# Optimization experiments

Measured on AMD Instinct MI355X. Metric: run time of the kernel, lower is better.

The kernel has to match this reference:

```python
"""Two layers of a hybrid autoregressive decoder trunk with parallel head groups.

Each layer (pre-RMSNorm everywhere, residual stream shared by all sub-layers):
  1. macaron half-step SwiGLU FFN:  x += 0.5 * FFN1(RMSNorm(x))
  2. parallel head-group token mixing from ONE combined input projection:
       - stick-breaking attention group (8 heads x 64, strictly causal, no softmax, no positions)
       - mLSTM matrix-memory group (4 heads x 128, exp input gate, sigmoid forget gate,
         running-max stabiliser, chunkwise-parallel form, short causal conv on q/k)
     head-group outputs concatenated -> ONE output projection, x += out
  3. cross-attention (4 heads, QK-norm, softmax) into 256 memory tokens mem
  4. macaron half-step SwiGLU FFN:  x += 0.5 * FFN2(RMSNorm(x))

Inputs:  x (BATCH, SEQ, D_MODEL) float32, mem (BATCH, 256, D_MODEL) float32,
         per-layer parameters stacked along a leading DEPTH axis.
Output:  (BATCH, SEQ, D_MODEL)
"""
import jax, jax.numpy as jnp
from jax import lax
import numpy as np

D_MODEL = 1024
BATCH = 8
SEQ = 2048
DEPTH = 2

MEM_LEN = 256
SB_HEADS = 8
SB_HEAD_DIM = 64
SB_WIDTH = SB_HEADS * SB_HEAD_DIM
SB_BLOCK = 128
ML_HEADS = 4
ML_HEAD_DIM = 128
ML_WIDTH = ML_HEADS * ML_HEAD_DIM
ML_CHUNK = 64
CONV_WIDTH = 4
MIX_WIDTH = SB_WIDTH + ML_WIDTH
N_IN = 3 * SB_WIDTH + 4 * ML_WIDTH + 2 * ML_HEADS
X_HEADS = 4
X_HEAD_DIM = D_MODEL // X_HEADS
D_FF = 2816
EPS = 1e-6


def rms_norm(x, g):
    xf = x.astype(jnp.float32)
    y = xf * lax.rsqrt(jnp.mean(xf * xf, axis=-1, keepdims=True) + EPS)
    return (y * g.astype(jnp.float32)).astype(x.dtype)


def swiglu(x, w_gate, w_up, w_down):
    return (jax.nn.silu(x @ w_gate) * (x @ w_up)) @ w_down


def split_heads(a, n_heads, head_dim):
    b, s, _ = a.shape
    return a.reshape(b, s, n_heads, head_dim).transpose(0, 2, 1, 3)


def merge_heads(a):
    b, h, s, d = a.shape
    return a.transpose(0, 2, 1, 3).reshape(b, s, h * d)


def causal_depthwise_conv(u, w, b):
    k_width = w.shape[0]
    s = u.shape[1]
    up = jnp.pad(u, ((0, 0), (k_width - 1, 0), (0, 0)))
    y = b
    for j in range(k_width):
        y = y + up[:, j:j + s] * w[j]
    return y


def stick_breaking_attention(q, k, v):
    """q,k,v (B,H,S,d). A[t,s] = beta[t,s] * prod_{s<j<t} (1 - beta[t,j]), s < t."""
    _, _, s_len, d = q.shape
    scale = d ** -0.5
    outs = []
    for blk in range(s_len // SB_BLOCK):
        q0 = blk * SB_BLOCK
        end = q0 + SB_BLOCK
        qb = q[:, :, q0:end].astype(jnp.float32)
        kb = k[:, :, :end].astype(jnp.float32)
        z = jnp.einsum('bhtd,bhsd->bhts', qb, kb) * scale
        t_idx = q0 + jnp.arange(SB_BLOCK)[:, None]
        s_idx = jnp.arange(end)[None, :]
        strict = s_idx < t_idx
        log_not = jnp.where(strict, jax.nn.log_sigmoid(-z), 0.0)
        later = lax.cumsum(log_not, axis=3, reverse=True) - log_not
        a = jnp.where(strict, jnp.exp(jax.nn.log_sigmoid(z) + later), 0.0)
        outs.append(jnp.einsum('bhts,bhsd->bhtd', a, v[:, :, :end].astype(jnp.float32)))
    return jnp.concatenate(outs, axis=2).astype(v.dtype)


def mlstm_chunkwise(q, k, v, i_pre, f_pre):
    """q,k,v (B,H,S,d); i_pre,f_pre (B,H,S). Stabilised mLSTM, chunkwise-parallel.
    C_t = f_t C_{t-1} + i_t k_t v_t^T, n_t = f_t n_{t-1} + i_t k_t,
    h_t = (q_t C_t) / max(|q_t . n_t|, 1), i_t = exp(i_pre), f_t = sigmoid(f_pre),
    all states carried divided by exp(m_t) with running max m_t."""
    b_sz, h_sz, s_len, d = q.shape
    n_chunks = s_len // ML_CHUNK
    qf = q.astype(jnp.float32) * (d ** -0.5)
    kf = k.astype(jnp.float32)
    vf = v.astype(jnp.float32)
    log_i = i_pre.astype(jnp.float32)
    log_f = jax.nn.log_sigmoid(f_pre.astype(jnp.float32))

    def to_chunks(a):
        return jnp.moveaxis(a.reshape(b_sz, h_sz, n_chunks, ML_CHUNK, *a.shape[3:]), 2, 0)

    causal = jnp.tril(jnp.ones((ML_CHUNK, ML_CHUNK), dtype=bool))

    def step(carry, xs):
        c_st, n_st, m_st = carry
        qc, kc, vc, li, lf = xs
        bcum = jnp.cumsum(lf, axis=-1)
        dmat = jnp.where(causal, bcum[..., :, None] - bcum[..., None, :] + li[..., None, :], -jnp.inf)
        inter = bcum + m_st[..., None]
        m_t = jnp.maximum(jnp.max(dmat, axis=-1), inter)
        w_intra = jnp.exp(dmat - m_t[..., None])
        w_inter = jnp.exp(inter - m_t)
        sc = jnp.einsum('bhtd,bhsd->bhts', qc, kc) * w_intra
        num = jnp.einsum('bhts,bhsd->bhtd', sc, vc) + w_inter[..., None] * jnp.einsum('bhtd,bhde->bhte', qc, c_st)
        den = jnp.sum(sc, axis=-1) + w_inter * jnp.einsum('bhtd,bhd->bht', qc, n_st)
        h = num / jnp.maximum(jnp.abs(den), jnp.exp(-m_t))[..., None]
        m_new = m_t[..., -1]
        w_state = jnp.exp(bcum[..., -1:] - bcum + li - m_new[..., None])
        decay = jnp.exp(bcum[..., -1] + m_st - m_new)
        c_new = decay[..., None, None] * c_st + jnp.einsum('bhs,bhsd,bhse->bhde', w_state, kc, vc)
        n_new = decay[..., None] * n_st + jnp.einsum('bhs,bhsd->bhd', w_state, kc)
        return (c_new, n_new, m_new), h

    init = (jnp.zeros((b_sz, h_sz, d, d), jnp.float32),
            jnp.zeros((b_sz, h_sz, d), jnp.float32),
            jnp.zeros((b_sz, h_sz), jnp.float32))
    xs = (to_chunks(qf), to_chunks(kf), to_chunks(vf), to_chunks(log_i), to_chunks(log_f))
    _, hs = lax.scan(step, init, xs)
    return jnp.moveaxis(hs, 0, 2).reshape(b_sz, h_sz, s_len, d).astype(q.dtype)


def memory_cross_attention(u, mem_n, w_xq, w_xk, w_xv, g_qnorm, g_knorm, w_xo):
    q = rms_norm(split_heads(u @ w_xq, X_HEADS, X_HEAD_DIM), g_qnorm)
    k = rms_norm(split_heads(mem_n @ w_xk, X_HEADS, X_HEAD_DIM), g_knorm)
    v = split_heads(mem_n @ w_xv, X_HEADS, X_HEAD_DIM)
    s = jnp.einsum('bhtd,bhmd->bhtm', q.astype(jnp.float32), k.astype(jnp.float32)) * (X_HEAD_DIM ** -0.5)
    p = jax.nn.softmax(s, axis=-1)
    o = jnp.einsum('bhtm,bhmd->bhtd', p, v.astype(jnp.float32)).astype(u.dtype)
    return merge_heads(o) @ w_xo


def hybrid_layer(x, mem, g_ff1, w_ff1_gate, w_ff1_up, w_ff1_down, g_mix, w_in, b_gate,
                 w_conv, b_conv, g_mlstm_head, w_out, g_xattn, g_mem, w_xq, w_xk, w_xv,
                 g_qnorm, g_knorm, w_xo, g_ff2, w_ff2_gate, w_ff2_up, w_ff2_down):
    x = x + 0.5 * swiglu(rms_norm(x, g_ff1), w_ff1_gate, w_ff1_up, w_ff1_down)

    u = rms_norm(x, g_mix)
    proj = u @ w_in
    sizes = (SB_WIDTH,) * 3 + (ML_WIDTH,) * 4 + (ML_HEADS, ML_HEADS)
    sb_q, sb_k, sb_v, ml_q, ml_k, ml_v, ml_o, ml_i, ml_f = jnp.split(
        proj, np.cumsum(sizes)[:-1].tolist(), axis=-1)

    sb = stick_breaking_attention(split_heads(sb_q, SB_HEADS, SB_HEAD_DIM),
                                  split_heads(sb_k, SB_HEADS, SB_HEAD_DIM),
                                  split_heads(sb_v, SB_HEADS, SB_HEAD_DIM))
    sb = merge_heads(sb)

    qk = jax.nn.silu(causal_depthwise_conv(jnp.concatenate([ml_q, ml_k], axis=-1), w_conv, b_conv))
    ml_qc, ml_kc = jnp.split(qk, 2, axis=-1)
    i_pre = (ml_i + b_gate[:ML_HEADS]).transpose(0, 2, 1)
    f_pre = (ml_f + b_gate[ML_HEADS:]).transpose(0, 2, 1)
    hm = mlstm_chunkwise(split_heads(ml_qc, ML_HEADS, ML_HEAD_DIM),
                         split_heads(ml_kc, ML_HEADS, ML_HEAD_DIM),
                         split_heads(ml_v, ML_HEADS, ML_HEAD_DIM), i_pre, f_pre)
    hm = rms_norm(hm, g_mlstm_head[:, None, :])
    ml = merge_heads(hm) * jax.nn.sigmoid(ml_o)

    x = x + jnp.concatenate([sb, ml], axis=-1) @ w_out

    x = x + memory_cross_attention(rms_norm(x, g_xattn), rms_norm(mem, g_mem),
                                   w_xq, w_xk, w_xv, g_qnorm, g_knorm, w_xo)

    x = x + 0.5 * swiglu(rms_norm(x, g_ff2), w_ff2_gate, w_ff2_up, w_ff2_down)
    return x


def setup_inputs(seed: int = 0) -> dict:
    key = jax.random.key(seed)
    ks = jax.random.split(key, 32)
    f32 = jnp.float32

    def w(k, shape, fan_in):
        return jax.random.normal(k, shape, f32) * (fan_in ** -0.5)

    def gain(k, shape):
        return 1.0 + 0.02 * jax.random.normal(k, shape, f32)

    L = DEPTH
    i_bias = 0.1 * jax.random.normal(ks[8], (L, ML_HEADS), f32)
    f_bias = 3.0 + 0.5 * jax.random.normal(ks[9], (L, ML_HEADS), f32)
    return {
        "x": jax.random.normal(ks[0], (BATCH, SEQ, D_MODEL), f32),
        "mem": jax.random.normal(ks[1], (BATCH, MEM_LEN, D_MODEL), f32),
        "g_ff1": gain(ks[2], (L, D_MODEL)),
        "w_ff1_gate": w(ks[3], (L, D_MODEL, D_FF), D_MODEL),
        "w_ff1_up": w(ks[4], (L, D_MODEL, D_FF), D_MODEL),
        "w_ff1_down": w(ks[5], (L, D_FF, D_MODEL), D_FF),
        "g_mix": gain(ks[6], (L, D_MODEL)),
        "w_in": w(ks[7], (L, D_MODEL, N_IN), D_MODEL),
        "b_gate": jnp.concatenate([i_bias, f_bias], axis=-1),
        "w_conv": w(ks[10], (L, CONV_WIDTH, 2 * ML_WIDTH), CONV_WIDTH),
        "b_conv": 0.02 * jax.random.normal(ks[11], (L, 2 * ML_WIDTH), f32),
        "g_mlstm_head": gain(ks[12], (L, ML_HEADS, ML_HEAD_DIM)),
        "w_out": w(ks[13], (L, MIX_WIDTH, D_MODEL), MIX_WIDTH),
        "g_xattn": gain(ks[14], (L, D_MODEL)),
        "g_mem": gain(ks[15], (L, D_MODEL)),
        "w_xq": w(ks[16], (L, D_MODEL, D_MODEL), D_MODEL),
        "w_xk": w(ks[17], (L, D_MODEL, D_MODEL), D_MODEL),
        "w_xv": w(ks[18], (L, D_MODEL, D_MODEL), D_MODEL),
        "g_qnorm": gain(ks[19], (L, X_HEAD_DIM)),
        "g_knorm": gain(ks[20], (L, X_HEAD_DIM)),
        "w_xo": w(ks[21], (L, D_MODEL, D_MODEL), D_MODEL),
        "g_ff2": gain(ks[22], (L, D_MODEL)),
        "w_ff2_gate": w(ks[23], (L, D_MODEL, D_FF), D_MODEL),
        "w_ff2_up": w(ks[24], (L, D_MODEL, D_FF), D_MODEL),
        "w_ff2_down": w(ks[25], (L, D_FF, D_MODEL), D_FF),
    }


def reference(x, mem, g_ff1, w_ff1_gate, w_ff1_up, w_ff1_down, g_mix, w_in, b_gate,
              w_conv, b_conv, g_mlstm_head, w_out, g_xattn, g_mem, w_xq, w_xk, w_xv,
              g_qnorm, g_knorm, w_xo, g_ff2, w_ff2_gate, w_ff2_up, w_ff2_down):
    for l in range(DEPTH):
        x = hybrid_layer(x, mem, g_ff1[l], w_ff1_gate[l], w_ff1_up[l], w_ff1_down[l],
                         g_mix[l], w_in[l], b_gate[l], w_conv[l], b_conv[l],
                         g_mlstm_head[l], w_out[l], g_xattn[l], g_mem[l], w_xq[l],
                         w_xk[l], w_xv[l], g_qnorm[l], g_knorm[l], w_xo[l], g_ff2[l],
                         w_ff2_gate[l], w_ff2_up[l], w_ff2_down[l])
    return x
```

## Files before the change

### kernel.hip

```cpp
#include <hip/hip_runtime.h>
#include <hip/hip_cooperative_groups.h>
#include <cstdio>
#include <cstdint>
namespace cg = cooperative_groups;

#ifndef MK_ONE
#define MK_ONE 1
#endif

#ifndef PH_MASK
#define PH_MASK 0x1ff
#endif
#define PH_ON(k) (((PH_MASK) >> (k)) & 1)
#define LAS __attribute__((address_space(3)))
typedef unsigned short bf16_t;
typedef short bf16x8 __attribute__((ext_vector_type(8)));
typedef float f32x4 __attribute__((ext_vector_type(4)));
typedef unsigned u32x4 __attribute__((ext_vector_type(4)));
typedef unsigned u32x2 __attribute__((ext_vector_type(2)));

constexpr int BATCH = 8, SEQ = 2048, D = 1024, M = BATCH * SEQ, FF = 2816, NGU = 2 * FF, NIN = 3592, NINP = 3584, MEML = 256, MM = BATCH * MEML;
constexpr float EPS = 1e-6f;
constexpr int NPH = 26;

constexpr size_t MiB = 1u << 20;
constexpr size_t WS_CTL = 0;
constexpr size_t WS_SS = 64 * 1024;
constexpr size_t WS_SSM = WS_SS + 2 * MiB;
constexpr size_t WS_GI = WS_SSM + 128 * 1024;
constexpr size_t WS_GF = WS_GI + 256 * 1024;
constexpr size_t WS_WG = WS_GF + 256 * 1024;
constexpr size_t WS_MLS = WS_WG + 64 * 1024;
constexpr size_t WS_WGB = WS_MLS + 16 * 1024;
constexpr size_t WS_W = 3 * MiB;
constexpr size_t W_GU1 = WS_W, W_D1 = W_GU1 + 11 * MiB, W_IN = W_D1 + 5 * MiB + 512 * 1024, W_OUT = W_IN + 7 * MiB, W_XQ = W_OUT + 2 * MiB, W_XO = W_XQ + 2 * MiB,
                 W_GU2 = W_XO + 2 * MiB, W_D2 = W_GU2 + 11 * MiB, W_END = W_D2 + 5 * MiB + 512 * 1024;
constexpr size_t WS_WKV = 49 * MiB;
constexpr size_t WS_XB = 57 * MiB;
constexpr size_t WS_BIG = 89 * MiB;
constexpr size_t WS_MIXO = 201 * MiB;
constexpr size_t WS_KV = 233 * MiB;
constexpr size_t WS_MEMB = 249 * MiB;
constexpr size_t WS_END = 254 * MiB;
static_assert(W_END == 49 * MiB, "weight map");

constexpr int RING_BYTES = 131072;
constexpr int XSCR_OFF = RING_BYTES;
constexpr int MISC_OFF = XSCR_OFF + 4096;
constexpr int RT_OFF = 139264;
constexpr int LDS_BYTES = 147456;

typedef float f32x2_t __attribute__((ext_vector_type(2)));
typedef __bf16 bf16x2_t __attribute__((ext_vector_type(2)));
__device__ __forceinline__ unsigned pk(float lo, float hi) { f32x2_t v = {lo, hi}; bf16x2_t b = __builtin_convertvector(v, bf16x2_t); return __builtin_bit_cast(unsigned, b); }
// ... 16 lines not shown
__device__ __forceinline__ u32x2 trd(const LAS bf16_t* p) { return __builtin_bit_cast(u32x2, __builtin_amdgcn_ds_read_tr16_b64_v4i16((LAS v4i16_t*)p)); }
__device__ __forceinline__ float rowscale(const float* ss, int row) {
    const f32x4 a = *(const f32x4*)(ss + (size_t)row * 4);
    return __builtin_amdgcn_rsqf(((a.x + a.y) + (a.z + a.w)) * (1.f / 1024.f) + EPS);
}
#define LDS_WAIT() asm volatile("s_waitcnt lgkmcnt(0)" ::: "memory")
#define WG_BAR() do { asm volatile("s_waitcnt vmcnt(0) lgkmcnt(0)" ::: "memory"); __builtin_amdgcn_s_barrier(); asm volatile("" ::: "memory"); } while (0)
#define LBAR() do { asm volatile("s_waitcnt lgkmcnt(0)" ::: "memory"); __builtin_amdgcn_s_barrier(); asm volatile("" ::: "memory"); } while (0)

namespace pg8 {
constexpr int BM = 256, BK = 64, HALF = 128, HTB = HALF * BK * 2, STAGE_BYTES = 8 * HTB, NXCD = 8, WGM = 8;
__host__ __device__ __forceinline__ int lds_byte(int r, int c) { const int st = (r >> 4) * 2 + (c >> 5), rr = r & 15, cc = c & 31, ob = rr * 64 + cc * 2; return st * 1024 + (ob ^ (((ob >> 9) & 1) << 5)); }
__host__ __device__ __forceinline__ void stage_rc(int b, int& R, int& C) { const int st = b / 1024, sb = b % 1024, swz = sb ^ (((sb >> 9) & 1) << 5); R = (st >> 1) * 16 + swz / 64; C = (st & 1) * 32 + (swz % 64) / 2; }
__host__ __device__ __forceinline__ int perm32(int rho) { const int n = rho >> 4, i = rho & 15; return 8 * (i >> 2) + 4 * n + (i & 3); }
struct Unit { int pm, pn; };
struct Gemm { const bf16_t* A; const bf16_t* Bt; int M, N, K; };
struct StaticOrder {
    int nM, nN, nwg, G, c;
    __host__ __device__ void init(int M_, int N_, int G_, int c_) { nM = M_ / BM; nN = N_ / BM; nwg = nM * nN; G = G_; c = c_; }
    __host__ __device__ bool next(int i, Unit& u) const {
        const long L = (long)i * G + c; if (L >= nwg) return false;
        int wgid = (int)L; { const int q = nwg / NXCD, r = nwg % NXCD, xcd = wgid % NXCD, off = wgid / NXCD; wgid = (xcd < r ? xcd * (q + 1) : r * (q + 1) + (xcd - r) * q) + off; }
        const int nig = WGM * nN, gid = wgid / nig, fm = gid * WGM, gsz = (nM - fm) < WGM ? (nM - fm) : WGM;
        u.pm = fm + ((wgid % nig) % gsz); u.pn = (wgid % nig) / gsz; return true;
    }
};
typedef f32x4 Acc[2][2][4][2];

struct RowTab { const LAS float* rt; int base_pm; };
__device__ __forceinline__ float rs_get(const RowTab& T, const float* ss, const Unit& u, int rl) {
    return T.rt[((u.pm - T.base_pm) & 7) * BM + rl];
// ... 3 lines not shown
    bf16_t* H; const float* ss;
    __device__ __forceinline__ void operator()(const Acc& acc, const Unit& u, int wr, int wc, int fr, int fq, const RowTab& T) const {
        const int row0 = u.pm * BM + wr * 64 + fr, col0 = u.pn * HALF + wc * 32 + 8 * fq;
#pragma unroll
        for (int ai = 0; ai < 2; ++ai)
#pragma unroll
            for (int m = 0; m < 4; ++m) {
                const int row = row0 + ai * HALF + m * 16; const float r = rs_get(T, ss, u, ai * HALF + wr * 64 + m * 16 + fr);
                const float rs_ = r * -1.4426950408889634f, r2 = r * r;
                float hv[8];
#pragma unroll
                for (int n = 0; n < 2; ++n)
#pragma unroll
                    for (int e = 0; e < 4; ++e) { const float g = acc[ai][0][m][n][e], up = acc[ai][1][m][n][e]; hv[4 * n + e] = (g * up) * (r2 * frcp(1.f + __builtin_amdgcn_exp2f(g * rs_))); }
                u32x4 w; w.x = pk(hv[0], hv[1]); w.y = pk(hv[2], hv[3]); w.z = pk(hv[4], hv[5]); w.w = pk(hv[6], hv[7]);
                *(u32x4*)(H + (size_t)row * FF + col0) = w;
            }
    }
};
template <bool IN_F32, bool OUT_F32>
struct EpiResid {
    static constexpr bool USE_RT = false, AFTER_DRAIN = false; static constexpr const float* ss = nullptr;
    const float* xin; float* xout; bf16_t* xb; float* ssout; float alpha; LAS float* P;
    __device__ __forceinline__ void operator()(const Acc& acc, const Unit& u, int wr, int wc, int fr, int fq, const RowTab& T) const {
        const int row0 = u.pm * BM + wr * 64 + fr, col0 = u.pn * BM + wc * 32 + 8 * fq;
#pragma unroll
        for (int ai = 0; ai < 2; ++ai) {
            u32x4 xh[4][2];
            if (!IN_F32) {
#pragma unroll
                for (int m = 0; m < 4; ++m)
// ... 39 lines not shown
        for (int ai = 0; ai < 2; ++ai)
#pragma unroll
            for (int m = 0; m < 4; ++m) {
                const int row = row0 + ai * HALF + m * 16; const float r = rs_get(T, ss, u, ai * HALF + wr * 64 + m * 16 + fr);
#pragma unroll
                for (int bj = 0; bj < 2; ++bj) {
                    const f32x4 a = acc[ai][bj][m][0] * r, b = acc[ai][bj][m][1] * r;
                    u32x4 w; w.x = pk(a.x, a.y); w.y = pk(a.z, a.w); w.z = pk(b.x, b.y); w.w = pk(b.z, b.w);
                    *(u32x4*)(O + (size_t)row * ldc + col0 + bj * HALF) = w;
                }
            }
    }
};
struct EpiHeadNorm {
    static constexpr bool USE_RT = true, AFTER_DRAIN = false;
    bf16_t* O; int ldc; const float* ss; const float* gain0; const float* gain1; LAS float* P;
    __device__ __forceinline__ void operator()(const Acc& acc, const Unit& u, int wr, int wc, int fr, int fq, const RowTab& T) const {
        const int row0 = u.pm * BM + wr * 64 + fr, col0 = u.pn * BM + wc * 32 + 8 * fq;
        const bool normed = ((u.pn >> 2) & 1) == 0; const float* gain = (u.pn >= 8) ? gain1 : gain0;
        float rs[2][4];
#pragma unroll
        for (int ai = 0; ai < 2; ++ai)
#pragma unroll
            for (int m = 0; m < 4; ++m) {
                const float r = rs_get(T, ss, u, ai * HALF + wr * 64 + m * 16 + fr); rs[ai][m] = r; float sq = 0.f;
#pragma unroll
                for (int bj = 0; bj < 2; ++bj)
#pragma unroll
                    for (int n = 0; n < 2; ++n) { const f32x4 v = acc[ai][bj][m][n] * r; sq += (v.x * v.x + v.y * v.y) + (v.z * v.z + v.w * v.w); }
                sq += __shfl_xor(sq, 16); sq += __shfl_xor(sq, 32);
                if (fq == 0) P[(ai * HALF + wr * 64 + m * 16 + fr) * 4 + wc] = sq;
// ... 3 lines not shown
#pragma unroll
        for (int bj = 0; bj < 2; ++bj)
#pragma unroll
            for (int n = 0; n < 2; ++n) g[bj][n] = normed ? *(const f32x4*)(gain + bj * HALF + wc * 32 + 8 * fq + 4 * n) : (f32x4){1.f, 1.f, 1.f, 1.f};
#pragma unroll
        for (int ai = 0; ai < 2; ++ai)
#pragma unroll
            for (int m = 0; m < 4; ++m) {
                const int rl = ai * HALF + wr * 64 + m * 16 + fr; const f32x4 p = *(const LAS f32x4*)(P + rl * 4);
                const float tot = (p.x + p.y) + (p.z + p.w); const float rn = rs[ai][m] * (normed ? __builtin_amdgcn_rsqf(tot * (1.f / 256.f) + EPS) : 1.f);
                const int row = row0 + ai * HALF + m * 16;
#pragma unroll
                for (int bj = 0; bj < 2; ++bj) {
                    const f32x4 a = acc[ai][bj][m][0] * rn * g[bj][0], b = acc[ai][bj][m][1] * rn * g[bj][1];
                    u32x4 w; w.x = pk(a.x, a.y); w.y = pk(a.z, a.w); w.z = pk(b.x, b.y); w.w = pk(b.z, b.w);
                    *(u32x4*)(O + (size_t)row * ldc + col0 + bj * HALF) = w;
                }
            }
    }
};

template <class Epi>
__device__ __forceinline__ void gemm_phase(LAS unsigned char* lds, const Gemm g, const StaticOrder& S, const Epi& E) {
    int tid = threadIdx.x; asm volatile("" : "+v"(tid));
    const int wid = __builtin_amdgcn_readfirstlane(tid >> 6), lane = tid & 63, wr = wid >> 2, wc = wid & 3, fr = lane & 15, fq = lane >> 4;
    const int K = g.K, nt = K / BK;
    unsigned voffA[2], voffB[2];
#pragma unroll
    for (int i = 0; i < 2; ++i) { int R, C; stage_rc(tid * 16 + i * 8192, R, C); const int Rb = (R & ~31) + perm32(R & 31);
        voffA[i] = (unsigned)(R * K + C) * 2u; voffB[i] = (unsigned)(Rb * K + C) * 2u; }
    const size_t kstep = (size_t)(BK * 2);
// ... 19 lines not shown
    f32x4 rtv[4];
    if constexpr (Epi::USE_RT) {
#pragma unroll
        for (int j = 0; j < 4; ++j) { const int row = T.base_pm * BM + tid + 512 * j; rtv[j] = (row < g.M) ? *(const f32x4*)(E.ss + (size_t)row * 4) : (f32x4){1.f, 1.f, 1.f, 1.f}; }
    }
    Acc acc;
#pragma unroll
    for (int a = 0; a < 2; ++a)
#pragma unroll
        for (int b = 0; b < 2; ++b)
#pragma unroll
            for (int m = 0; m < 4; ++m)
#pragma unroll
                for (int n = 0; n < 2; ++n) acc[a][b][m][n] = (f32x4){0.f, 0.f, 0.f, 0.f};
    bf16x8 At[4][2], B0[2][2], B1[2][2];
    const char* cA = (const char*)g.A + (size_t)cur.pm * tstep; const char* cB = (const char*)g.Bt + (size_t)cur.pn * tstep;
    PG8_STAGE(PG8_SB(0, 0), cB, voffB); PG8_STAGE(PG8_SB(0, 1), cB + hstep, voffB); PG8_STAGE(PG8_SA(0, 0), cA, voffA); PG8_STAGE(PG8_SA(0, 1), cA + hstep, voffA);
    if constexpr (Epi::USE_RT) {
        LAS float* rtw = (LAS float*)(lds + RT_OFF);
#pragma unroll
        for (int j = 0; j < 4; ++j) rtw[tid + 512 * j] = __builtin_amdgcn_rsqf(((rtv[j].x + rtv[j].y) + (rtv[j].z + rtv[j].w)) * (1.f / 1024.f) + EPS);
        asm volatile("s_waitcnt lgkmcnt(0)" ::: "memory");
    }
    if (wr == 1) PG8_BAR;
    PG8_WAIT_V(2); PG8_BAR;
    PG8_STAGE(PG8_SB(1, 0), cB + kstep, voffB); PG8_STAGE(PG8_SA(1, 0), cA + kstep, voffA); PG8_STAGE(PG8_SB(1, 1), cB + hstep + kstep, voffB);
    PG8_WAIT_V(6); PG8_BAR;
    for (;;) {
        const bool has_next = S.next(ui + 1, nxt);
        const char* nA = has_next ? (const char*)g.A + (size_t)nxt.pm * tstep : cA; const char* nB = has_next ? (const char*)g.Bt + (size_t)nxt.pn * tstep : cB;
        for (int t = 0; t < nt; t += 2) {
            const bool last = (t == nt - 2);
            const char* a1 = cA + (size_t)(t + 1) * kstep;
            const char* a2 = last ? nA : cA + (size_t)(t + 2) * kstep; const char* b2 = last ? nB : cB + (size_t)(t + 2) * kstep;
            const char* a3 = a2 + kstep; const char* b3 = b2 + kstep;
            PG8_LDB(B0, 0, 0); PG8_LDB(B1, 0, 1); PG8_SCHED; PG8_LDA(At, 0, 0); PG8_STAGE(PG8_SA(1, 1), a1 + hstep, voffA);
            PG8_WAIT_V(8); PG8_WAIT_L(0); PG8_BAR; PG8_MMA(0, 0, At, B0); PG8_MMA(0, 1, At, B1); PG8_BAR; PG8_SCHED;
            PG8_LDA(At, 0, 1); PG8_STAGE(PG8_SB(0, 0), b2, voffB); PG8_STAGE(PG8_SB(0, 1), b2 + hstep, voffB); PG8_STAGE(PG8_SA(0, 0), a2, voffA);
            PG8_WAIT_V(8); PG8_WAIT_L(0); PG8_BAR; PG8_MMA(1, 0, At, B0); PG8_MMA(1, 1, At, B1); PG8_BAR; PG8_SCHED;
            PG8_LDB(B0, 1, 0); PG8_LDB(B1, 1, 1); PG8_SCHED; PG8_LDA(At, 1, 0); PG8_STAGE(PG8_SA(0, 1), a2 + hstep, voffA);
            PG8_WAIT_V(8); PG8_WAIT_L(0); PG8_BAR; PG8_MMA(0, 0, At, B0); PG8_MMA(0, 1, At, B1); PG8_BAR; PG8_SCHED;
            PG8_LDA(At, 1, 1); PG8_STAGE(PG8_SB(1, 0), b3, voffB); PG8_STAGE(PG8_SB(1, 1), b3 + hstep, voffB); PG8_STAGE(PG8_SA(1, 0), a3, voffA);
            PG8_WAIT_V(8); PG8_WAIT_L(0); PG8_BAR; PG8_MMA(1, 0, At, B0); PG8_MMA(1, 1, At, B1); PG8_BAR; PG8_SCHED;
        }
        if (wr == 0) PG8_BAR;
// ... 14 lines not shown
    PG8_BAR;
    if constexpr (Epi::AFTER_DRAIN) E(acc, cur, wr, wc, fr, fq, T);
#undef PG8_SA
#undef PG8_SB
#undef PG8_STAGE
#undef PG8_LDA
#undef PG8_LDB
#undef PG8_MMA
#undef PG8_WAIT_V
#undef PG8_WAIT_L
#undef PG8_BAR
#undef PG8_SCHED
}
}

struct Args { const float* in[25]; float* out; unsigned char* ws; int ph_lo, ph_hi; };

struct Ctx {
    LAS unsigned char* lds; int tid, lane, wave, G, blk;
};

__device__ __forceinline__ void tr_item(const float* W, int ldw, const float* g, int K, bf16_t* dst, int k0, int n0, int drow0, LAS float* scr, int lane) {
    { f32x4 v[8]; const int c4 = (lane & 7) * 4;
#pragma unroll
      for (int i = 0; i < 8; ++i) { const int kk = (lane >> 3) + 8 * i; v[i] = *(const f32x4*)(W + (size_t)(k0 + kk) * ldw + n0 + c4); }
#pragma unroll
      for (int i = 0; i < 8; ++i) { const int kk = (lane >> 3) + 8 * i; f32x4 t = v[i]; if (g) t = t * g[k0 + kk];
          LAS float* d = scr + kk * 33 + c4; d[0] = t.x; d[1] = t.y; d[2] = t.z; d[3] = t.w; } }
    LDS_WAIT(); asm volatile("" ::: "memory");
    const int c = lane & 7;
#pragma unroll
// ... 56 lines not shown
            if (j < 8) { w0 = a.in[6][ll * D + k] * a.in[7][(size_t)ll * D * NIN + (size_t)k * NIN + NINP + j]; w1 = a.in[6][ll * D + k + 1] * a.in[7][(size_t)ll * D * NIN + (size_t)(k + 1) * NIN + NINP + j]; }
            ((unsigned*)wgb)[idx] = pk(w0, w1);
        }
        if (C.blk == 0 && C.tid < 64) ((unsigned*)(ws + WS_CTL))[C.tid * 64] = 0u;
    }
}

__device__ __forceinline__ void gates_pass(const Ctx& C, const Args& a, int l, const float* ss) {
    const int hb = C.G / 2;
    if (C.blk < hb) return;
    unsigned char* ws = a.ws;
    const bf16_t* xbp = (const bf16_t*)(ws + WS_XB); const bf16_t* wgb = (const bf16_t*)(ws + WS_WGB) + (size_t)l * 16 * 1024;
    float* gi = (float*)(ws + WS_GI); float* gf = (float*)(ws + WS_GF);
    const float* bg = a.in[8] + l * 8;
    const int lane = C.lane, fr = lane & 15, fq = lane >> 4;
    const int gw = (C.blk - hb) * 8 + C.wave, NGW = (C.G - hb) * 8;
    for (int task = gw; task < M / 16; task += NGW) {
        const int row0 = task * 16;
        const bf16_t* ap = xbp + (size_t)(row0 + fr) * D + 8 * fq; const bf16_t* bp = wgb + fr * 1024 + 8 * fq;
        f32x4 acc = (f32x4){0.f, 0.f, 0.f, 0.f};
#pragma unroll 8
        for (int kk = 0; kk < 32; ++kk) acc = mfma16(*(const bf16x8*)(ap + 32 * kk), *(const bf16x8*)(bp + 32 * kk), acc);
        if (fr < 8) {
            const int r0 = row0 + 4 * fq, b = r0 >> 11, s = r0 & 2047, h = fr & 3; const float bias = bg[fr];
            f32x4 o;
#pragma unroll
            for (int e = 0; e < 4; ++e) { const float pre = acc[e] * rowscale(ss, r0 + e) + bias; o[e] = (fr < 4) ? pre : fminf(pre, 0.f) - flog(1.f + fexp(-fabsf(pre))); }
            *(f32x4*)((fr < 4 ? gi : gf) + (size_t)(b * 4 + h) * SEQ + s) = o;
        }
    }
}

// ... 293 lines not shown
        }
    }
}

constexpr int XA_KS = 264;
constexpr int XA_BUF = 64 * XA_KS * 2;
template <bool QL = false>
__device__ __forceinline__ void xattn_unit(const Ctx& C, const bf16_t* qn, const bf16_t* kv, bf16_t* obuf, int l, int b, int h, int qb, const LAS bf16_t* qlds = nullptr, int kvoff = 0) {
    const int tid = C.tid, lane = C.lane, wid = C.wave, fr = lane & 15, fq = lane >> 4;
    const int t = qb * 128 + wid * 16 + fr;
    const size_t qrow = (size_t)b * SEQ + t;
    bf16x8 qf[8];
    if (QL) { const LAS bf16_t* qp = qlds + (wid * 16 + fr) * XA_KS + 8 * fq;
#pragma unroll
      for (int kk = 0; kk < 8; ++kk) qf[kk] = *(const LAS bf16x8*)(qp + 32 * kk); }
    else { const bf16_t* qp = qn + qrow * D + h * 256 + 8 * fq;
#pragma unroll
      for (int kk = 0; kk < 8; ++kk) qf[kk] = *(const bf16x8*)(qp + 32 * kk); }
    const int ss_ = tid >> 3, sc_ = tid & 7;
    const bf16_t* kbase = kv + ((size_t)b * MEML + ss_) * 4096 + l * 2048 + h * 256 + 8 * sc_;
#define XA_SRC(s_) (((s_) < 4) ? kbase + (size_t)(64 * (s_)) * 4096 : kbase + 1024 + (size_t)(64 * ((s_) - 4)) * 4096)
    u32x4 st[2][4];
#pragma unroll
    for (int i = 0; i < 4; ++i) { st[0][i] = *(const u32x4*)(XA_SRC(0) + 64 * i); st[1][i] = *(const u32x4*)(XA_SRC(1) + 64 * i); }
    f32x4 S[16];
    int cur = 0;
#pragma unroll
    for (int c = 0; c < 4; ++c) {
        LAS bf16_t* Kc = (LAS bf16_t*)(C.lds + kvoff + cur * XA_BUF);
#pragma unroll
        for (int i = 0; i < 4; ++i) *(LAS u32x4*)(Kc + ss_ * XA_KS + 8 * sc_ + 64 * i) = st[c & 1][i];
// ... 32 lines not shown
#pragma unroll
        for (int i = 0; i < 4; ++i) *(LAS u32x4*)(Vc + ss_ * XA_KS + 8 * sc_ + 64 * i) = st[c & 1][i];
        if (c < 2) { const bf16_t* nb = XA_SRC(c + 6);
#pragma unroll
            for (int i = 0; i < 4; ++i) st[c & 1][i] = *(const u32x4*)(nb + 64 * i); }
        LBAR();
#pragma unroll
        for (int dt = 0; dt < 16; ++dt) {
            const LAS bf16_t* vr = Vc + (4 * fq + (fr >> 2)) * XA_KS + 16 * dt + 4 * (fr & 3);
            const bf16x8 v0 = mk8(trd(vr), trd(vr + 16 * XA_KS)), v1 = mk8(trd(vr + 32 * XA_KS), trd(vr + 48 * XA_KS));
            O[dt] = mfma16(v0, pf[2 * c], O[dt]); O[dt] = mfma16(v1, pf[2 * c + 1], O[dt]);
        }
        cur ^= 1;
    }
    const float inv = 1.f / sum;
    bf16_t* op = obuf + qrow * D + h * 256 + 4 * fq;
#pragma unroll
    for (int dt = 0; dt < 16; ++dt) { u32x2 w; w.x = pk(O[dt][0] * inv, O[dt][1] * inv); w.y = pk(O[dt][2] * inv, O[dt][3] * inv); *(u32x2*)(op + 16 * dt) = w; }
    LBAR();
}

struct EpiQXattn {
    static constexpr bool USE_RT = true, AFTER_DRAIN = true;
    const float* ss; const float* gain; LAS float* P; LAS unsigned char* lds; const bf16_t* kv; bf16_t* obuf; int l;
    __device__ __forceinline__ void operator()(const pg8::Acc& acc, const pg8::Unit& u, int wr, int wc, int fr, int fq, const pg8::RowTab& T) const {
        using namespace pg8;
        f32x4 g[2][2];
#pragma unroll
        for (int bj = 0; bj < 2; ++bj)
#pragma unroll
            for (int n = 0; n < 2; ++n) g[bj][n] = *(const f32x4*)(gain + bj * HALF + wc * 32 + 8 * fq + 4 * n);
        float rn[2][4];
#pragma unroll
        for (int ai = 0; ai < 2; ++ai)
#pragma unroll
            for (int m = 0; m < 4; ++m) {
                const float r = rs_get(T, ss, u, ai * HALF + wr * 64 + m * 16 + fr); rn[ai][m] = r; float sq = 0.f;
#pragma unroll
                for (int bj = 0; bj < 2; ++bj)
#pragma unroll
                    for (int n = 0; n < 2; ++n) { const f32x4 v = acc[ai][bj][m][n] * r; sq += (v.x * v.x + v.y * v.y) + (v.z * v.z + v.w * v.w); }
                sq += __shfl_xor(sq, 16); sq += __shfl_xor(sq, 32);
                if (fq == 0) P[(ai * HALF + wr * 64 + m * 16 + fr) * 4 + wc] = sq;
            }
        LBAR();
#pragma unroll
        for (int ai = 0; ai < 2; ++ai)
#pragma unroll
            for (int m = 0; m < 4; ++m) { const f32x4 p = *(const LAS f32x4*)(P + (ai * HALF + wr * 64 + m * 16 + fr) * 4);
                rn[ai][m] *= __builtin_amdgcn_rsqf(((p.x + p.y) + (p.z + p.w)) * (1.f / 256.f) + EPS); }
        Ctx C2; { int t_ = threadIdx.x; asm volatile("" : "+v"(t_)); C2.tid = t_; C2.lane = t_ & 63; C2.wave = __builtin_amdgcn_readfirstlane(t_ >> 6); } C2.lds = lds; C2.G = gridDim.x; C2.blk = blockIdx.x;
        LAS bf16_t* Qs = (LAS bf16_t*)lds;
        const int b = u.pm >> 3, h = u.pn;
        u32x4 qw[2][4][2];
#pragma unroll
        for (int hf = 0; hf < 2; ++hf)
#pragma unroll
            for (int m = 0; m < 4; ++m)
#pragma unroll
                for (int bj = 0; bj < 2; ++bj) {
// ... 65 lines not shown
            const unsigned tg = og / nx;
            if (og + 1u == (tg + 1u) * nx) xb_add(&bar[XB_TOPGEN], 1u);
            else XB_SPIN(xb_ld(&bar[XB_TOPGEN]) == tg, bar);
            __builtin_amdgcn_fence(__ATOMIC_ACQUIRE, "agent");
            xb_add(&bar[XB_XGEN(b.x)], 1u);
            asm volatile("s_waitcnt vmcnt(0)" ::: "memory");
        } else {
            XB_SPIN(xb_ld(&bar[XB_XGEN(b.x)]) == gen, bar);
            __builtin_amdgcn_fence(__ATOMIC_ACQUIRE, "agent");
            asm volatile("s_waitcnt vmcnt(0)" ::: "memory");
        }
    }
    __syncthreads();
}

__global__ void __launch_bounds__(512, 2) fwd_kernel(Args a) {
    extern __shared__ __attribute__((aligned(16))) unsigned char lds_raw[];
    Ctx C; C.lds = (LAS unsigned char*)lds_raw; C.G = gridDim.x; C.blk = blockIdx.x;
    unsigned char* ws = a.ws;
    const int lo = a.ph_lo, hi = a.ph_hi;
#define xb ((bf16_t*)(a.ws + WS_XB))
#define big ((bf16_t*)(a.ws + WS_BIG))
#define mixo ((bf16_t*)(a.ws + WS_MIXO))
#define qn big
#define ob (big + (size_t)M * D)
#define ssb0 ((float*)(a.ws + WS_SS))
#define ssb1 (ssb0 + (size_t)M * 4)
    LAS float* P = (LAS float*)(C.lds + XSCR_OFF);
    volatile LAS int* misc = (volatile LAS int*)(C.lds + MISC_OFF);
    XcdBarrier xbar; xbar.bar = nullptr; xbar.x = 0; xbar.st = nullptr;
    if (hi - lo > 1) {
        if (threadIdx.x < 2) misc[8 + threadIdx.x] = 0;
        __syncthreads();
        xbar = xcd_barrier_post((unsigned*)(ws + WS_CTL) + CW_BAR, (volatile LAS unsigned*)(misc + 8));
    }
#ifndef PROBE_DUP_LO
#define PROBE_DUP_LO 0
#define PROBE_DUP_N 0
#endif
    for (int it = lo; it < hi; ++it) {
        const int rep = (PROBE_DUP_N > 0 && it >= PROBE_DUP_LO + PROBE_DUP_N && it < PROBE_DUP_LO + 2 * PROBE_DUP_N) ? 1 : 0;
        const int ph = (PROBE_DUP_N > 0 && it >= PROBE_DUP_LO + PROBE_DUP_N) ? it - PROBE_DUP_N : it;
        const int l = ph / 13, p = ph % 13;
#define RELAUNDER() do { int t_ = threadIdx.x; asm volatile("" : "+v"(t_)); C.tid = t_; C.lane = t_ & 63; C.wave = __builtin_amdgcn_readfirstlane(t_ >> 6); } while (0)
        RELAUNDER();
        if (p == 0) conv_phase(C, a, l);
        else if (p == 1 || p == 11) {
            pg8::Gemm g{xb, (const bf16_t*)(ws + (p == 1 ? W_GU1 : W_GU2)), M, NGU, D}; pg8::StaticOrder S; S.init(M, NGU, C.G, C.blk);
            pg8::EpiSwiglu E{big, p == 1 ? ssb0 : ssb1};
            pg8::gemm_phase(C.lds, g, S, E);
            if (ph == 1 && rep == 0) {
                pg8::Gemm g2{(const bf16_t*)(ws + WS_MEMB), (const bf16_t*)(ws + WS_WKV), MM, 4096, D}; pg8::StaticOrder S2; S2.init(MM, 4096, C.G, (C.blk + C.G / 2) % C.G);
                pg8::EpiHeadNorm E2{(bf16_t*)(ws + WS_KV), 4096, (const float*)(ws + WS_SSM), a.in[19], a.in[19] + 256, P};
                pg8::gemm_phase(C.lds, g2, S2, E2);
            }
        } else if (p == 2 || p == 12) {
            pg8::Gemm g{big, (const bf16_t*)(ws + (p == 2 ? W_D1 : W_D2)), M, D, FF}; pg8::StaticOrder S; S.init(M, D, C.G, C.blk);
            if (ph == 2) { pg8::EpiResid<true, false> E{a.in[0], a.out, xb, ssb1, 0.5f, P}; pg8::gemm_phase(C.lds, g, S, E); }
            else if (ph == NPH - 1) { pg8::EpiResid<false, true> E{a.in[0], a.out, xb, ssb0, 0.5f, P}; pg8::gemm_phase(C.lds, g, S, E); }
            else { pg8::EpiResid<false, false> E{a.in[0], a.out, xb, p == 2 ? ssb1 : ssb0, 0.5f, P}; pg8::gemm_phase(C.lds, g, S, E); }
        } else if (p == 3) {
            pg8::Gemm g{xb, (const bf16_t*)(ws + W_IN), M, NINP, D}; pg8::StaticOrder S; S.init(M, NINP, C.G, C.blk);
            pg8::EpiProj E{big, NINP, ssb1};
            pg8::gemm_phase(C.lds, g, S, E);
            RELAUNDER();
            gates_pass(C, a, l, ssb1);
        } else if (p == 4 || p == 6) {
            unsigned* ctr = (unsigned*)(ws + WS_CTL) + 64 * (2 * l + (p == 6 ? 1 : 0) + 4 * rep);
            if (C.tid == 0) misc[0] = (int)atomicAdd(ctr, 1u);
            LBAR();
            int idx = misc[0];
            LBAR();
// ... 7 lines not shown
                idx = misc[0];
                LBAR();
            }
        } else if (p == 5) {
            mlstm_scan(C, a);
        } else if (p == 7) {
            pg8::Gemm g{mixo, (const bf16_t*)(ws + W_OUT), M, D, D}; pg8::StaticOrder S; S.init(M, D, C.G, C.blk);
            pg8::EpiResid<false, false> E{a.in[0], a.out, xb, ssb0, 1.0f, P};
            pg8::gemm_phase(C.lds, g, S, E);
        } else if (p == 8) {
            pg8::Gemm g{xb, (const bf16_t*)(ws + W_XQ), M, D, D}; pg8::StaticOrder S; S.init(M, D, C.G, C.blk);
            if ((M / 256) * (D / 256) == C.G) {
                EpiQXattn EQ{ssb0, a.in[18] + l * 256, P, C.lds, (const bf16_t*)(ws + WS_KV), ob, l};
                pg8::gemm_phase(C.lds, g, S, EQ);
            } else {
            pg8::EpiHeadNorm E{qn, D, ssb0, a.in[18] + l * 256, a.in[18] + l * 256, P};
            pg8::gemm_phase(C.lds, g, S, E);
            asm volatile("s_waitcnt vmcnt(0)" ::: "memory"); __syncthreads();
            RELAUNDER();
            { pg8::Unit u; for (int i = 0; S.next(i, u); ++i) { const int b = u.pm >> 3, qb0 = (u.pm & 7) * 2;
                xattn_unit(C, qn, (const bf16_t*)(ws + WS_KV), ob, l, b, u.pn, qb0); xattn_unit(C, qn, (const bf16_t*)(ws + WS_KV), ob, l, b, u.pn, qb0 + 1); } }
            }
        } else if (p == 9) {
        } else if (p == 10) {
            pg8::Gemm g{ob, (const bf16_t*)(ws + W_XO), M, D, D}; pg8::StaticOrder S; S.init(M, D, C.G, C.blk);
            pg8::EpiResid<false, false> E{a.in[0], a.out, xb, ssb1, 1.0f, P};
            pg8::gemm_phase(C.lds, g, S, E);
        }
        if (it + 1 < hi && p != 9) {
            if (lo < 0) cg::this_grid().sync();
            xcd_barrier(xbar);
        }
    }
}

#undef xb
#undef big
#undef mixo
#undef qn
#undef ob
#undef ssb0
#undef ssb1
extern "C" void kernel_launch(void* const* d_in, const int* in_sizes, int n_in, void* d_out, int out_size, void* d_ws, size_t ws_size, hipStream_t stream) {
    static int grid = 0;
    if (grid == 0) {
        if (n_in != 25 || out_size != M * D || ws_size < WS_END) { fprintf(stderr, "kernel_launch: unexpected problem (n_in %d out %d ws %zu)\n", n_in, out_size, ws_size); grid = -1; return; }
        int dev = 0, cus = 0, per_cu = 0;
        hipGetDevice(&dev); hipDeviceGetAttribute(&cus, hipDeviceAttributeMultiprocessorCount, dev);
        hipFuncSetAttribute((const void*)fwd_kernel, hipFuncAttributeMaxDynamicSharedMemorySize, LDS_BYTES);
        hipOccupancyMaxActiveBlocksPerMultiprocessor(&per_cu, (const void*)fwd_kernel, 512, LDS_BYTES);
        if (per_cu < 1) per_cu = 1;
        grid = cus * per_cu;
        (void)hipGetLastError();
        { const int shp[4][2] = {{M, NGU}, {M, NINP}, {M, D}, {MM, 4096}}; bool ok = true;
          for (int s = 0; s < 4 && ok; ++s) for (int c = 0; c < grid && ok; ++c) { pg8::StaticOrder S; S.init(shp[s][0], shp[s][1], grid, c); pg8::Unit u; int base = -1;
              for (int i = 0; S.next(i, u); ++i) { if (base < 0) base = (u.pm >> 3) << 3; if (u.pm < base || u.pm >= base + 8) ok = false; } }
          if (!ok) { fprintf(stderr, "kernel_launch: unit order does not keep a workgroup inside one 8-panel group on a %d-workgroup grid; nothing launched\n", grid); grid = -1; return; } }
    }
    if (grid < 0) return;
    if (hipMemsetAsync((char*)d_ws + WS_CTL, 0, CTL_ZERO_BYTES, stream) != hipSuccess) { fprintf(stderr, "kernel_launch: memset failed\n"); return; }
    Args a{};
    for (int i = 0; i < 25; ++i) a.in[i] = (const float*)d_in[i];
    a.out = (float*)d_out; a.ws = (unsigned char*)d_ws;
#if MK_ONE
    a.ph_lo = 0; a.ph_hi = NPH + PROBE_DUP_N;
    void* args[] = {&a};
    hipError_t e = hipLaunchCooperativeKernel((const void*)fwd_kernel, dim3(grid), dim3(512), args, LDS_BYTES, stream);
    if (e != hipSuccess) fprintf(stderr, "cooperative launch failed: %s (grid %d)\n", hipGetErrorString(e), grid);
#else
#ifndef PH_LIMIT
#define PH_LIMIT NPH
#endif
    for (int ph = 0; ph < PH_LIMIT; ++ph) { a.ph_lo = ph; a.ph_hi = ph + 1; hipLaunchKernelGGL(fwd_kernel, dim3(grid), dim3(512), LDS_BYTES, stream, a); }
#endif
}
```

Before: 1.888 ms.

## Replace global barriers with per-batch-group barriers for row-local phases

Adds per-group counters so workgroups that only touch one batch's 8-panel row group sync with the other members of that group, not with the whole grid, at phase boundaries whose dependencies stay row-local. Intermediate buffers (H, q/ob) are laid out per batch group with a stride so each group owns its slice. The host checks that the static unit order maps every workgroup to a single batch group before turning this on. This cuts global barrier cost and lets groups drift apart. The risks are correctness if some dependency is not row-local, and load imbalance across groups.

```diff
diff --git a/kernel.hip b/kernel.hip
--- a/kernel.hip
+++ b/kernel.hip
@@ -38,6 +38,8 @@
 constexpr size_t WS_WKV = 49 * MiB;
 constexpr size_t WS_XB = 57 * MiB;
 constexpr size_t WS_BIG = 89 * MiB;
+constexpr size_t GRP_STRIDE = 14 * MiB;
+constexpr size_t GX_H = GRP_STRIDE - 2048 * (size_t)FF * 2, GX_Q = GRP_STRIDE - 2048 * (size_t)D * 2;
 constexpr size_t WS_MIXO = 201 * MiB;
 constexpr size_t WS_KV = 233 * MiB;
 constexpr size_t WS_MEMB = 249 * MiB;
@@ -84,7 +86,7 @@
 __host__ __device__ __forceinline__ void stage_rc(int b, int& R, int& C) { const int st = b / 1024, sb = b % 1024, swz = sb ^ (((sb >> 9) & 1) << 5); R = (st >> 1) * 16 + swz / 64; C = (st & 1) * 32 + (swz % 64) / 2; }
 __host__ __device__ __forceinline__ int perm32(int rho) { const int n = rho >> 4, i = rho & 15; return 8 * (i >> 2) + 4 * n + (i & 3); }
 struct Unit { int pm, pn; };
-struct Gemm { const bf16_t* A; const bf16_t* Bt; int M, N, K; };
+struct Gemm { const bf16_t* A; const bf16_t* Bt; int M, N, K; size_t gx = 0; };
 struct StaticOrder {
     int nM, nN, nwg, G, c;
     __host__ __device__ void init(int M_, int N_, int G_, int c_) { nM = M_ / BM; nN = N_ / BM; nwg = nM * nN; G = G_; c = c_; }
@@ -118,7 +120,7 @@
 #pragma unroll
                     for (int e = 0; e < 4; ++e) { const float g = acc[ai][0][m][n][e], up = acc[ai][1][m][n][e]; hv[4 * n + e] = (g * up) * (r2 * frcp(1.f + __builtin_amdgcn_exp2f(g * rs_))); }
                 u32x4 w; w.x = pk(hv[0], hv[1]); w.y = pk(hv[2], hv[3]); w.z = pk(hv[4], hv[5]); w.w = pk(hv[6], hv[7]);
-                *(u32x4*)(H + (size_t)row * FF + col0) = w;
+                *(u32x4*)(H + (size_t)row * FF + (size_t)(u.pm >> 3) * (GX_H / 2) + col0) = w;
             }
     }
 };
@@ -188,7 +190,7 @@
 };
 struct EpiHeadNorm {
     static constexpr bool USE_RT = true, AFTER_DRAIN = false;
-    bf16_t* O; int ldc; const float* ss; const float* gain0; const float* gain1; LAS float* P;
+    bf16_t* O; int ldc; const float* ss; const float* gain0; const float* gain1; LAS float* P; size_t gxo;
     __device__ __forceinline__ void operator()(const Acc& acc, const Unit& u, int wr, int wc, int fr, int fq, const RowTab& T) const {
         const int row0 = u.pm * BM + wr * 64 + fr, col0 = u.pn * BM + wc * 32 + 8 * fq;
         const bool normed = ((u.pn >> 2) & 1) == 0; const float* gain = (u.pn >= 8) ? gain1 : gain0;
@@ -222,7 +224,7 @@
                 for (int bj = 0; bj < 2; ++bj) {
                     const f32x4 a = acc[ai][bj][m][0] * rn * g[bj][0], b = acc[ai][bj][m][1] * rn * g[bj][1];
                     u32x4 w; w.x = pk(a.x, a.y); w.y = pk(a.z, a.w); w.z = pk(b.x, b.y); w.w = pk(b.z, b.w);
-                    *(u32x4*)(O + (size_t)row * ldc + col0 + bj * HALF) = w;
+                    *(u32x4*)(O + (size_t)row * ldc + (size_t)(u.pm >> 3) * gxo + col0 + bj * HALF) = w;
                 }
             }
     }
@@ -272,7 +274,7 @@
 #pragma unroll
                 for (int n = 0; n < 2; ++n) acc[a][b][m][n] = (f32x4){0.f, 0.f, 0.f, 0.f};
     bf16x8 At[4][2], B0[2][2], B1[2][2];
-    const char* cA = (const char*)g.A + (size_t)cur.pm * tstep; const char* cB = (const char*)g.Bt + (size_t)cur.pn * tstep;
+    const char* cA = (const char*)g.A + (size_t)cur.pm * tstep + (size_t)(cur.pm >> 3) * g.gx; const char* cB = (const char*)g.Bt + (size_t)cur.pn * tstep;
     PG8_STAGE(PG8_SB(0, 0), cB, voffB); PG8_STAGE(PG8_SB(0, 1), cB + hstep, voffB); PG8_STAGE(PG8_SA(0, 0), cA, voffA); PG8_STAGE(PG8_SA(0, 1), cA + hstep, voffA);
     if constexpr (Epi::USE_RT) {
         LAS float* rtw = (LAS float*)(lds + RT_OFF);
@@ -286,7 +288,7 @@
     PG8_WAIT_V(6); PG8_BAR;
     for (;;) {
         const bool has_next = S.next(ui + 1, nxt);
-        const char* nA = has_next ? (const char*)g.A + (size_t)nxt.pm * tstep : cA; const char* nB = has_next ? (const char*)g.Bt + (size_t)nxt.pn * tstep : cB;
+        const char* nA = has_next ? (const char*)g.A + (size_t)nxt.pm * tstep + (size_t)(nxt.pm >> 3) * g.gx : cA; const char* nB = has_next ? (const char*)g.Bt + (size_t)nxt.pn * tstep : cB;
         for (int t = 0; t < nt; t += 2) {
             const bool last = (t == nt - 2);
             const char* a1 = cA + (size_t)(t + 1) * kstep;
@@ -331,7 +333,7 @@
 }
 }
 
-struct Args { const float* in[25]; float* out; unsigned char* ws; int ph_lo, ph_hi; };
+struct Args { const float* in[25]; float* out; unsigned char* ws; int ph_lo, ph_hi, use_group, pad; };
 
 struct Ctx {
     LAS unsigned char* lds; int tid, lane, wave, G, blk;
@@ -418,8 +420,10 @@
     float* gi = (float*)(ws + WS_GI); float* gf = (float*)(ws + WS_GF);
     const float* bg = a.in[8] + l * 8;
     const int lane = C.lane, fr = lane & 15, fq = lane >> 4;
-    const int gw = (C.blk - hb) * 8 + C.wave, NGW = (C.G - hb) * 8;
-    for (int task = gw; task < M / 16; task += NGW) {
+    const bool grp = a.use_group != 0;
+    const int gw = grp ? (((C.blk - hb) >> 3) * 8 + C.wave) : ((C.blk - hb) * 8 + C.wave), NGW = grp ? ((((C.G - hb) + 7) >> 3) * 8) : ((C.G - hb) * 8);
+    const int tbase = grp ? (C.blk & 7) * (SEQ / 16) : 0, tend = grp ? tbase + SEQ / 16 : M / 16;
+    for (int task = tbase + gw; task < tend; task += NGW) {
         const int row0 = task * 16;
         const bf16_t* ap = xbp + (size_t)(row0 + fr) * D + 8 * fq; const bf16_t* bp = wgb + fr * 1024 + 8 * fq;
         f32x4 acc = (f32x4){0.f, 0.f, 0.f, 0.f};
@@ -743,7 +747,7 @@
     if (QL) { const LAS bf16_t* qp = qlds + (wid * 16 + fr) * XA_KS + 8 * fq;
 #pragma unroll
       for (int kk = 0; kk < 8; ++kk) qf[kk] = *(const LAS bf16x8*)(qp + 32 * kk); }
-    else { const bf16_t* qp = qn + qrow * D + h * 256 + 8 * fq;
+    else { const bf16_t* qp = qn + qrow * D + (size_t)b * (GX_Q / 2) + h * 256 + 8 * fq;
 #pragma unroll
       for (int kk = 0; kk < 8; ++kk) qf[kk] = *(const bf16x8*)(qp + 32 * kk); }
     const int ss_ = tid >> 3, sc_ = tid & 7;
@@ -806,7 +810,7 @@
         cur ^= 1;
     }
     const float inv = 1.f / sum;
-    bf16_t* op = obuf + qrow * D + h * 256 + 4 * fq;
+    bf16_t* op = obuf + qrow * D + (size_t)b * (GX_Q / 2) + h * 256 + 4 * fq;
 #pragma unroll
     for (int dt = 0; dt < 16; ++dt) { u32x2 w; w.x = pk(O[dt][0] * inv, O[dt][1] * inv); w.y = pk(O[dt][2] * inv, O[dt][3] * inv); *(u32x2*)(op + 16 * dt) = w; }
     LBAR();
@@ -817,11 +821,6 @@
     const float* ss; const float* gain; LAS float* P; LAS unsigned char* lds; const bf16_t* kv; bf16_t* obuf; int l;
     __device__ __forceinline__ void operator()(const pg8::Acc& acc, const pg8::Unit& u, int wr, int wc, int fr, int fq, const pg8::RowTab& T) const {
         using namespace pg8;
-        f32x4 g[2][2];
-#pragma unroll
-        for (int bj = 0; bj < 2; ++bj)
-#pragma unroll
-            for (int n = 0; n < 2; ++n) g[bj][n] = *(const f32x4*)(gain + bj * HALF + wc * 32 + 8 * fq + 4 * n);
         float rn[2][4];
 #pragma unroll
         for (int ai = 0; ai < 2; ++ai)
@@ -836,6 +835,11 @@
                 if (fq == 0) P[(ai * HALF + wr * 64 + m * 16 + fr) * 4 + wc] = sq;
             }
         LBAR();
+        f32x4 g[2][2];
+#pragma unroll
+        for (int bj = 0; bj < 2; ++bj)
+#pragma unroll
+            for (int n = 0; n < 2; ++n) g[bj][n] = *(const f32x4*)(gain + bj * HALF + wc * 32 + 8 * fq + 4 * n);
 #pragma unroll
         for (int ai = 0; ai < 2; ++ai)
 #pragma unroll
@@ -931,6 +935,22 @@
     __syncthreads();
 }
 
+constexpr int CW_GRP = 8192, CW_GMASK = 12288;
+template <bool HEAVY>
+__device__ __forceinline__ void group_barrier(unsigned* gctr, unsigned target) {
+    asm volatile("s_waitcnt vmcnt(0)" ::: "memory");
+    __syncthreads();
+    if (threadIdx.x == 0) {
+        if (HEAVY) { __builtin_amdgcn_fence(__ATOMIC_RELEASE, "agent"); asm volatile("s_waitcnt vmcnt(0)" ::: "memory"); }
+        (void)xb_add(gctr, 1u);
+        unsigned sp = 0u;
+        while (xb_ld(gctr) < target) { __builtin_amdgcn_s_sleep(1); if (++sp > XB_SPIN_CAP) break; }
+        __builtin_amdgcn_fence(__ATOMIC_ACQUIRE, "agent");
+        asm volatile("s_waitcnt vmcnt(0)" ::: "memory");
+    }
+    __syncthreads();
+}
+
 __global__ void __launch_bounds__(512, 2) fwd_kernel(Args a) {
     extern __shared__ __attribute__((aligned(16))) unsigned char lds_raw[];
     Ctx C; C.lds = (LAS unsigned char*)lds_raw; C.G = gridDim.x; C.blk = blockIdx.x;
@@ -940,7 +960,7 @@
 #define big ((bf16_t*)(a.ws + WS_BIG))
 #define mixo ((bf16_t*)(a.ws + WS_MIXO))
 #define qn big
-#define ob (big + (size_t)M * D)
+#define ob (big + (size_t)(4 * MiB / 2))
 #define ssb0 ((float*)(a.ws + WS_SS))
 #define ssb1 (ssb0 + (size_t)M * 4)
     LAS float* P = (LAS float*)(C.lds + XSCR_OFF);
@@ -955,6 +975,9 @@
 #define PROBE_DUP_LO 0
 #define PROBE_DUP_N 0
 #endif
+    unsigned gk = 0u; const unsigned gmembers = (unsigned)((C.G - (C.blk & 7) + 7) / 8);
+    int glocal = -1;
+    if (a.use_group && hi - lo > 1 && threadIdx.x == 0) __hip_atomic_fetch_or((unsigned*)(ws + WS_CTL) + CW_GMASK + (C.blk & 7), 1u << xb_xcc_id(), __ATOMIC_RELAXED, __HIP_MEMORY_SCOPE_AGENT);
     for (int it = lo; it < hi; ++it) {
         const int rep = (PROBE_DUP_N > 0 && it >= PROBE_DUP_LO + PROBE_DUP_N && it < PROBE_DUP_LO + 2 * PROBE_DUP_N) ? 1 : 0;
         const int ph = (PROBE_DUP_N > 0 && it >= PROBE_DUP_LO + PROBE_DUP_N) ? it - PROBE_DUP_N : it;
@@ -968,11 +991,11 @@
             pg8::gemm_phase(C.lds, g, S, E);
             if (ph == 1 && rep == 0) {
                 pg8::Gemm g2{(const bf16_t*)(ws + WS_MEMB), (const bf16_t*)(ws + WS_WKV), MM, 4096, D}; pg8::StaticOrder S2; S2.init(MM, 4096, C.G, (C.blk + C.G / 2) % C.G);
-                pg8::EpiHeadNorm E2{(bf16_t*)(ws + WS_KV), 4096, (const float*)(ws + WS_SSM), a.in[19], a.in[19] + 256, P};
+                pg8::EpiHeadNorm E2{(bf16_t*)(ws + WS_KV), 4096, (const float*)(ws + WS_SSM), a.in[19], a.in[19] + 256, P, 0};
                 pg8::gemm_phase(C.lds, g2, S2, E2);
             }
         } else if (p == 2 || p == 12) {
-            pg8::Gemm g{big, (const bf16_t*)(ws + (p == 2 ? W_D1 : W_D2)), M, D, FF}; pg8::StaticOrder S; S.init(M, D, C.G, C.blk);
+            pg8::Gemm g{big, (const bf16_t*)(ws + (p == 2 ? W_D1 : W_D2)), M, D, FF, GX_H}; pg8::StaticOrder S; S.init(M, D, C.G, C.blk);
             if (ph == 2) { pg8::EpiResid<true, false> E{a.in[0], a.out, xb, ssb1, 0.5f, P}; pg8::gemm_phase(C.lds, g, S, E); }
             else if (ph == NPH - 1) { pg8::EpiResid<false, true> E{a.in[0], a.out, xb, ssb0, 0.5f, P}; pg8::gemm_phase(C.lds, g, S, E); }
             else { pg8::EpiResid<false, false> E{a.in[0], a.out, xb, p == 2 ? ssb1 : ssb0, 0.5f, P}; pg8::gemm_phase(C.lds, g, S, E); }
@@ -1010,7 +1033,7 @@
                 EpiQXattn EQ{ssb0, a.in[18] + l * 256, P, C.lds, (const bf16_t*)(ws + WS_KV), ob, l};
                 pg8::gemm_phase(C.lds, g, S, EQ);
             } else {
-            pg8::EpiHeadNorm E{qn, D, ssb0, a.in[18] + l * 256, a.in[18] + l * 256, P};
+            pg8::EpiHeadNorm E{qn, D, ssb0, a.in[18] + l * 256, a.in[18] + l * 256, P, GX_Q / 2};
             pg8::gemm_phase(C.lds, g, S, E);
             asm volatile("s_waitcnt vmcnt(0)" ::: "memory"); __syncthreads();
             RELAUNDER();
@@ -1019,13 +1042,18 @@
             }
         } else if (p == 9) {
         } else if (p == 10) {
-            pg8::Gemm g{ob, (const bf16_t*)(ws + W_XO), M, D, D}; pg8::StaticOrder S; S.init(M, D, C.G, C.blk);
+            pg8::Gemm g{ob, (const bf16_t*)(ws + W_XO), M, D, D, GX_Q}; pg8::StaticOrder S; S.init(M, D, C.G, C.blk);
             pg8::EpiResid<false, false> E{a.in[0], a.out, xb, ssb1, 1.0f, P};
             pg8::gemm_phase(C.lds, g, S, E);
         }
         if (it + 1 < hi && p != 9) {
             if (lo < 0) cg::this_grid().sync();
-            xcd_barrier(xbar);
+            const bool grp = a.use_group && (p == 1 || p == 2 || p == 7 || p == 8 || p == 10 || p == 11);
+            if (grp) {
+                if (glocal < 0) glocal = (__builtin_popcount(xb_ld((unsigned*)(ws + WS_CTL) + CW_GMASK + (C.blk & 7))) == 1) ? 1 : 0;
+                ++gk; unsigned* gctr = (unsigned*)(ws + WS_CTL) + CW_GRP + 64 * (C.blk & 7);
+                if (glocal) group_barrier<false>(gctr, gk * gmembers); else group_barrier<true>(gctr, gk * gmembers);
+            } else xcd_barrier(xbar);
         }
     }
 }
@@ -1055,7 +1083,16 @@
     }
     if (grid < 0) return;
     if (hipMemsetAsync((char*)d_ws + WS_CTL, 0, CTL_ZERO_BYTES, stream) != hipSuccess) { fprintf(stderr, "kernel_launch: memset failed\n"); return; }
+    static int use_group = -1;
+    if (use_group < 0) {
+        bool ok = (grid % 16 == 0);
+        const int shp2[3] = {NGU, NINP, D};
+        for (int s2 = 0; s2 < 3 && ok; ++s2) for (int c = 0; c < grid && ok; ++c) { pg8::StaticOrder S; S.init(M, shp2[s2], grid, c); pg8::Unit u;
+            for (int i = 0; S.next(i, u); ++i) if ((u.pm >> 3) != (c & 7)) ok = false; }
+        use_group = ok ? 1 : 0;
+    }
     Args a{};
+    a.use_group = use_group;
     for (int i = 0; i < 25; ++i) a.in[i] = (const float*)d_in[i];
     a.out = (float*)d_out; a.ws = (unsigned char*)d_ws;
 #if MK_ONE
```

Measured after the change: 1.862 ms. No clear change (-1.4%).
